# Performance work log

Measured on AMD Instinct MI355X. Metric: run time of the kernel, lower is better.

Reference implementation:

```python
import math
import jax, jax.numpy as jnp
from jax import lax
import numpy as np

D_MODEL = 1024
BATCH = 16
SEQ = 4096
DEPTH = 2
DEC_BATCH = 32
DEC_SEQ = 2048

GRID_W = 64
D_FF = 2816
C_A = 512
H_A = 8
N_A = 64
R_W = 64
R_A = 64
R_G = 128
LNX_EPS = 64e-5
C_B = 256
H_B = 4
N_B = 64
NA_KH = 8
NA_KW = 16
C_C = 256
H_C = 4
DQ = 32
DV = 64
Q_BLOCK = 128
RMS_EPS = 1e-6
SUBLN_EPS = 1e-5
RW_COLS = 3 * C_A + R_W + R_A + R_G
NA_COLS = 3 * C_B
DF_COLS = 3 * C_C
GATE_COLS = 3 * D_MODEL
IN_COLS = RW_COLS + NA_COLS + DF_COLS + GATE_COLS


def _rmsnorm(x, g, eps=RMS_EPS):
    x32 = x.astype(jnp.float32)
    y = x32 * lax.rsqrt(jnp.mean(x32 * x32, axis=-1, keepdims=True) + eps)
    return (y * g.astype(jnp.float32)).astype(x.dtype)


def _swiglu(x, w_gate, w_up, w_down):
    return (jax.nn.silu(x @ w_gate) * (x @ w_up)) @ w_down


def _wkv7_scan(r, decay, k, v, a, b, reverse):
    B, L, H, N = r.shape
    xs = tuple(jnp.moveaxis(t, 1, 0) for t in (r, decay, k, v, a, b))

    def step(S, inp):
        r_t, d_t, k_t, v_t, a_t, b_t = inp
        sa = jnp.einsum('bhvk,bhk->bhv', S, a_t)
        S = S * d_t[:, :, None, :] + sa[..., None] * b_t[:, :, None, :] + v_t[..., None] * k_t[:, :, None, :]
        return S, jnp.einsum('bhvk,bhk->bhv', S, r_t)

    S0 = jnp.zeros((B, H, N, N), jnp.float32)
    _, y = lax.scan(step, S0, xs, reverse=reverse)
    return jnp.moveaxis(y, 0, 1)


def _rwkv7_branch(z, mu, w0, w2, a0, a2, k_a, r_k, k_k, g2, lnx_g, lnx_b):
    B, L, _ = z.shape
    f32 = jnp.float32
    prev = jnp.pad(z, ((0, 0), (1, 0), (0, 0)))[:, :L]
    nxt = jnp.pad(z, ((0, 0), (0, 1), (0, 0)))[:, 1:]
    z = z + mu[0] * (prev - z) + mu[1] * (nxt - z)
    r, k, v, w_lo, a_lo, g_lo = jnp.split(
        z, [C_A, 2 * C_A, 3 * C_A, 3 * C_A + R_W, 3 * C_A + R_W + R_A], axis=-1)

    def heads(t):
        return t.astype(f32).reshape(B, L, H_A, N_A)

    r, k, v = heads(r), heads(k), heads(v)
    kk = k * k_k.astype(f32).reshape(H_A, N_A)
    kk = kk / jnp.maximum(jnp.sqrt(jnp.sum(kk * kk, axis=-1, keepdims=True)), 1e-12)
    wt = jnp.tanh(w_lo.astype(f32))
    a_lo = a_lo.astype(f32)

    def direction(d, reverse):
        w = -jax.nn.softplus(-(w0[d].astype(f32) + wt @ w2[d].astype(f32))) - 0.5
        decay = heads(jnp.exp(-jnp.exp(w)))
        a = heads(jax.nn.sigmoid(a0[d].astype(f32) + a_lo @ a2[d].astype(f32)))
        kd = k * (1.0 + (a - 1.0) * k_a[d].astype(f32).reshape(H_A, N_A))
        y = _wkv7_scan(r, decay, kd, v, -kk, kk * a, reverse)
        bonus = jnp.sum(r * kd * r_k[d].astype(f32), axis=-1, keepdims=True) * v
        return y, bonus

    y_f, bonus_f = direction(0, False)
    y_b, bonus_b = direction(1, True)
    y = y_f + y_b
    mean = jnp.mean(y, axis=-1, keepdims=True)
    var = jnp.mean(jnp.square(y - mean), axis=-1, keepdims=True)
    y = (y - mean) * lax.rsqrt(var + LNX_EPS)
    y = y.reshape(B, L, C_A) * lnx_g.astype(f32) + lnx_b.astype(f32) + (bonus_f + bonus_b).reshape(B, L, C_A)
    g = jax.nn.sigmoid(g_lo.astype(f32)) @ g2.astype(f32)
    return (y * g).astype(z.dtype)


def _neighbourhood_attention(q, k, v, rpb):
    B, L, H, N = q.shape
    f32 = jnp.float32
    rows = L // GRID_W
    kh = min(NA_KH, rows)
    qg = q.reshape(B, rows, GRID_W, H, N)
    kg = k.reshape(B, rows, GRID_W, H, N)
    vg = v.reshape(B, rows, GRID_W, H, N)
    cols = np.arange(GRID_W)
    col_idx = np.clip(cols - NA_KW // 2, 0, GRID_W - NA_KW)[:, None] + np.arange(NA_KW)[None, :]
    dc = col_idx - cols[:, None] + (NA_KW - 1)
    bias_c = jnp.transpose(rpb.astype(f32)[:, :, dc], (0, 2, 1, 3))
    scale = N ** -0.5

    def one_row(r):
        rs = jnp.clip(r - kh // 2, 0, rows - kh)
        k_win = lax.dynamic_slice_in_dim(kg, rs, kh, axis=1)[:, :, col_idx]
        v_win = lax.dynamic_slice_in_dim(vg, rs, kh, axis=1)[:, :, col_idx]
        q_r = lax.dynamic_index_in_dim(qg, r, axis=1, keepdims=False)
        s = jnp.einsum('bchn,bicjhn->bhcij', q_r, k_win, preferred_element_type=f32) * scale
        dr = rs + jnp.arange(kh) - r + (NA_KH - 1)
        s = s + jnp.take(bias_c, dr, axis=2)[None]
        p = jax.nn.softmax(s.reshape(B, H, GRID_W, kh * NA_KW), axis=-1).reshape(B, H, GRID_W, kh, NA_KW)
        return jnp.einsum('bhcij,bicjhn->bchn', p, v_win.astype(f32))

    out = lax.map(one_row, jnp.arange(rows))
    return jnp.transpose(out, (1, 0, 2, 3, 4)).reshape(B, L, H * N)


def _diff_attention(q, k, v, lam, lam_init, subln_g):
    B, L = q.shape[:2]
    f32 = jnp.float32
    nb = L // Q_BLOCK
    slopes = np.repeat(2.0 ** (-8.0 * np.arange(1, H_C + 1) / H_C), 2).astype(np.float32)
    pos = jnp.arange(L)
    qb = jnp.moveaxis(q.reshape(B, nb, Q_BLOCK, 2 * H_C, DQ), 1, 0)
    v32 = v.astype(f32)
    scale = DQ ** -0.5

    def one_block(args):
        q_blk, i = args
        s = jnp.einsum('bqgd,bkgd->bgqk', q_blk, k, preferred_element_type=f32) * scale
        qpos = i * Q_BLOCK + jnp.arange(Q_BLOCK)
        dist = jnp.abs(qpos[:, None] - pos[None, :]).astype(f32)
        s = s - slopes[:, None, None] * dist[None]
        p = jax.nn.softmax(s, axis=-1).reshape(B, H_C, 2, Q_BLOCK, L)
        attn = p[:, :, 0] - lam * p[:, :, 1]
        return jnp.einsum('bhqk,bkhd->bqhd', attn, v32)

    o = lax.map(one_block, (qb, jnp.arange(nb)))
    o = jnp.moveaxis(o, 0, 1).reshape(B, L, H_C, DV)
    o = o * lax.rsqrt(jnp.mean(o * o, axis=-1, keepdims=True) + SUBLN_EPS) * subln_g.astype(f32) * (1.0 - lam_init)
    return o.reshape(B, L, H_C * DV)


def _token_mixing(u, p, l):
    B, L, _ = u.shape
    f32 = jnp.float32
    proj = u @ p['w_in'][l]
    o1 = RW_COLS
    o2 = o1 + NA_COLS
    o3 = o2 + DF_COLS
    z_a, z_b, z_c, z_g = jnp.split(proj, [o1, o2, o3], axis=-1)
    y_a = _rwkv7_branch(z_a, p['rwkv_mu'][l], p['rwkv_w0'][l], p['rwkv_w2'][l], p['rwkv_a0'][l], p['rwkv_a2'][l],
                        p['rwkv_k_a'][l], p['rwkv_r_k'][l], p['rwkv_k_k'][l], p['rwkv_g2'][l],
                        p['rwkv_lnx_g'][l], p['rwkv_lnx_b'][l])
    qn, kn, vn = (t.reshape(B, L, H_B, N_B) for t in jnp.split(z_b, 3, axis=-1))
    y_b = _neighbourhood_attention(qn, kn, vn, p['na_rpb'][l]).astype(u.dtype)
    qd, kd, vd = jnp.split(z_c, 3, axis=-1)
    lam_init = 0.8 - 0.6 * math.exp(-0.3 * l)
    lp = p['diff_lam'][l].astype(f32)
    lam = jnp.exp(jnp.sum(lp[0] * lp[1])) - jnp.exp(jnp.sum(lp[2] * lp[3])) + lam_init
    y_c = _diff_attention(qd.reshape(B, L, 2 * H_C, DQ), kd.reshape(B, L, 2 * H_C, DQ),
                          vd.reshape(B, L, H_C, DV), lam, lam_init, p['diff_subln_g'][l]).astype(u.dtype)
    g_a, g_b, g_c = jnp.split(jax.nn.sigmoid(z_g), 3, axis=-1)
    m = g_a * (y_a @ p['p_a'][l]) + g_b * (y_b @ p['p_b'][l]) + g_c * (y_c @ p['p_c'][l])
    return m @ p['w_out'][l]


def _trunk(x, p):
    for l in range(DEPTH):
        x = x + 0.5 * _swiglu(_rmsnorm(x, p['ln_ffn1_g'][l]), p['ffn1_w_gate'][l], p['ffn1_w_up'][l], p['ffn1_w_down'][l])
        x = x + _token_mixing(_rmsnorm(x, p['ln_mix_g'][l]), p, l)
        x = x + 0.5 * _swiglu(_rmsnorm(x, p['ln_ffn2_g'][l]), p['ffn2_w_gate'][l], p['ffn2_w_up'][l], p['ffn2_w_down'][l])
    return _rmsnorm(x, p['final_g'])


def setup_inputs(seed: int = 0) -> dict:
    key = jax.random.key(seed)
    ks = list(jax.random.split(key, 48))
    f32 = jnp.float32

    def nrm(shape, scale):
        return scale * jax.random.normal(ks.pop(), shape, f32)

    def uni(shape, lo, hi):
        return jax.random.uniform(ks.pop(), shape, f32, lo, hi)

    return {
        'x_prompt': nrm((BATCH, SEQ, D_MODEL), 1.0),
        'x_sample': nrm((DEC_BATCH, DEC_SEQ, D_MODEL), 1.0),
        'ln_ffn1_g': 1.0 + nrm((DEPTH, D_MODEL), 0.1),
        'ffn1_w_gate': nrm((DEPTH, D_MODEL, D_FF), D_MODEL ** -0.5),
        'ffn1_w_up': nrm((DEPTH, D_MODEL, D_FF), D_MODEL ** -0.5),
        'ffn1_w_down': nrm((DEPTH, D_FF, D_MODEL), D_FF ** -0.5),
        'ln_mix_g': 1.0 + nrm((DEPTH, D_MODEL), 0.1),
        'w_in': nrm((DEPTH, D_MODEL, IN_COLS), D_MODEL ** -0.5),
        'rwkv_mu': uni((DEPTH, 2, RW_COLS), 0.0, 0.5),
        'rwkv_w0': uni((DEPTH, 2, C_A), -6.0, -1.0),
        'rwkv_w2': nrm((DEPTH, 2, R_W, C_A), 0.5 * R_W ** -0.5),
        'rwkv_a0': nrm((DEPTH, 2, C_A), 0.1),
        'rwkv_a2': nrm((DEPTH, 2, R_A, C_A), R_A ** -0.5),
        'rwkv_k_a': 1.0 + nrm((DEPTH, 2, C_A), 0.1),
        'rwkv_r_k': nrm((DEPTH, 2, H_A, N_A), 0.1),
        'rwkv_k_k': 0.85 + nrm((DEPTH, C_A), 0.05),
        'rwkv_g2': nrm((DEPTH, R_G, C_A), R_G ** -0.5),
        'rwkv_lnx_g': 1.0 + nrm((DEPTH, C_A), 0.1),
# ... rest of the reference not shown
```

## Files before the change

### kernel.hip

```cpp
#include <hip/hip_runtime.h>
#include <hip/hip_cooperative_groups.h>
#include <cstdio>
#include <cstdint>
namespace cg = cooperative_groups;

typedef unsigned short bf16_t;
typedef short bf16x8 __attribute__((ext_vector_type(8)));
typedef short s16x4 __attribute__((ext_vector_type(4)));
typedef float f32x4 __attribute__((ext_vector_type(4)));
typedef float f32x2 __attribute__((ext_vector_type(2)));
typedef unsigned u32x4 __attribute__((ext_vector_type(4)));
typedef unsigned u32x2 __attribute__((ext_vector_type(2)));
#define DI __device__ __forceinline__
#define MFMA16(a, b, c) __builtin_amdgcn_mfma_f32_16x16x32_bf16((a), (b), (c), 0, 0, 0)

constexpr int D = 1024, DFF = 2816, HT = 65536  , NLAYER = 2;
constexpr int ZC = 3328;
constexpr int INC = 6400;
constexpr int CA = 512;
constexpr float LOG2E = 1.4426950408889634f;

constexpr size_t WS_CTL = 0;
constexpr size_t WS_W = 4096;
constexpr size_t W_GU = 0;
constexpr size_t W_WD = W_GU + (size_t)2 * DFF * D;
constexpr size_t W_GU2 = W_WD + (size_t)D * DFF;
constexpr size_t W_WD2 = W_GU2 + (size_t)2 * DFF * D;
constexpr size_t W_IN = W_WD2 + (size_t)D * DFF;
constexpr size_t W_PA = W_IN + (size_t)INC * D;
constexpr size_t W_PB = W_PA + (size_t)D * 512;
constexpr size_t W_PC = W_PB + (size_t)D * 256;
constexpr size_t W_OUT = W_PC + (size_t)D * 256;
constexpr size_t W_G2 = W_OUT + (size_t)D * D;
constexpr size_t W_LAYER = W_G2 + (size_t)512 * 128;
constexpr size_t WS_XN = WS_W + 2 * W_LAYER * 2;
constexpr size_t WS_R = WS_XN + (size_t)HT * D * 2;
constexpr size_t WS_HID = WS_R;
constexpr size_t WS_Z = WS_R;
constexpr size_t WS_M = WS_R;
constexpr size_t WS_YF = WS_Z + (size_t)HT * ZC * 2;
constexpr size_t WS_YB = WS_YF + (size_t)HT * 512 * 2;
constexpr size_t WS_YN = WS_YB + (size_t)HT * 512 * 2;
constexpr size_t WS_YD = WS_YN + (size_t)HT * 256 * 2;
constexpr size_t WS_SG = WS_YD + (size_t)HT * 256 * 2;
constexpr size_t WS_BON = WS_SG + (size_t)HT * 128 * 2;
constexpr size_t WS_END = WS_BON + (size_t)2 * HT * 8 * 4;

struct Params {
  const float* in[31];
  float* out;
  unsigned char* ws;
};

typedef __bf16 bf16x2_t __attribute__((ext_vector_type(2)));
DI unsigned pack2(float lo, float hi) { const f32x2 v = {lo, hi}; const bf16x2_t b = __builtin_convertvector(v, bf16x2_t); return __builtin_bit_cast(unsigned, b); }
DI bf16_t f2bf(float x) { return (bf16_t)(pack2(x, x) & 0xffffu); }
DI float bf2f(bf16_t h) { return __uint_as_float(((unsigned)h) << 16); }
DI float lo2f(unsigned u) { return __uint_as_float(u << 16); }
DI float hi2f(unsigned u) { return __uint_as_float(u & 0xffff0000u); }
DI float xor16_sum(float v) { const auto r = __builtin_amdgcn_permlane16_swap(__float_as_uint(v), __float_as_uint(v), false, false); return __uint_as_float(r[0]) + __uint_as_float(r[1]); }
DI float xor32_sum(float v) { const auto r = __builtin_amdgcn_permlane32_swap(__float_as_uint(v), __float_as_uint(v), false, false); return __uint_as_float(r[0]) + __uint_as_float(r[1]); }
DI float xor16_max(float v) { const auto r = __builtin_amdgcn_permlane16_swap(__float_as_uint(v), __float_as_uint(v), false, false); return fmaxf(__uint_as_float(r[0]), __uint_as_float(r[1])); }
DI float xor32_max(float v) { const auto r = __builtin_amdgcn_permlane32_swap(__float_as_uint(v), __float_as_uint(v), false, false); return fmaxf(__uint_as_float(r[0]), __uint_as_float(r[1])); }
DI float fq_sum(float v) { return xor32_sum(xor16_sum(v)); }
DI float fq_max(float v) { return xor32_max(xor16_max(v)); }
DI float quad_sum(float v) {
  int t = __builtin_amdgcn_update_dpp(0, __float_as_int(v), 0xB1, 0xF, 0xF, true);
  v += __int_as_float(t);
  t = __builtin_amdgcn_update_dpp(0, __float_as_int(v), 0x4E, 0xF, 0xF, true);
  v += __int_as_float(t);
  return v;
}
DI float oct_sum(float v) {
  v = quad_sum(v);
  const int t = __builtin_amdgcn_update_dpp(0, __float_as_int(v), 0x141, 0xF, 0xF, true);
  return v + __int_as_float(t);
}
DI float row_sum16(float v) {
  v = oct_sum(v);
  const int t = __builtin_amdgcn_update_dpp(0, __float_as_int(v), 0x140, 0xF, 0xF, true);
  return v + __int_as_float(t);
}
DI float wave_sum(float v) { return fq_sum(row_sum16(v)); }
DI int otid() { int t = threadIdx.x; asm volatile("" : "+v"(t)); return t; }
DI float rcp_(float x) { return __builtin_amdgcn_rcpf(x); }
DI float sigmoidf_(float x) { return rcp_(1.0f + __expf(-x)); }

DI void convert_job(const float* __restrict__ src, int K, int N, bf16_t* __restrict__ dst, int mode, float* tile  ) {
  const int tid = otid();
  const int ntk = K / 64, ntn = N / 64, nt = ntk * ntn;
  for (int t = blockIdx.x; t < nt; t += gridDim.x) {
    const int tk = t / ntn, tn = t % ntn;
    const int k0 = tk * 64, n0 = tn * 64;
    __syncthreads();
#pragma unroll
    for (int i = 0; i < 8; ++i) {
      const int kk = (tid >> 6) + i * 8, nn = tid & 63;
      tile[kk * 65 + nn] = src[(size_t)(k0 + kk) * N + n0 + nn];
    }
    __syncthreads();
    const int nn = tid >> 3, kc = (tid & 7) * 8;
    const int n = n0 + nn;
    int row = n;
    if (mode == 1) row = (n >> 5) * 64 + (n & 31);
    else if (mode == 2) row = (n >> 5) * 64 + 32 + (n & 31);
    u32x4 pk;
#pragma unroll
    for (int i = 0; i < 4; ++i) pk[i] = pack2(tile[(kc + 2 * i) * 65 + nn], tile[(kc + 2 * i + 1) * 65 + nn]);
    *(u32x4*)(dst + (size_t)row * K + k0 + kc) = pk;
  }
}

DI void phase_convert(const Params& p, unsigned char* smem) {
  float* tile = (float*)smem;
  bf16_t* W = (bf16_t*)(p.ws + WS_W);
  for (int l = 0; l < NLAYER; ++l) {
    bf16_t* Wl = W + (size_t)l * W_LAYER;
    convert_job(p.in[3] + (size_t)l * D * DFF, D, DFF, Wl + W_GU, 1, tile);
    convert_job(p.in[4] + (size_t)l * D * DFF, D, DFF, Wl + W_GU, 2, tile);
    convert_job(p.in[5] + (size_t)l * DFF * D, DFF, D, Wl + W_WD, 0, tile);
    convert_job(p.in[27] + (size_t)l * D * DFF, D, DFF, Wl + W_GU2, 1, tile);
    convert_job(p.in[28] + (size_t)l * D * DFF, D, DFF, Wl + W_GU2, 2, tile);
    convert_job(p.in[29] + (size_t)l * DFF * D, DFF, D, Wl + W_WD2, 0, tile);
    convert_job(p.in[7] + (size_t)l * D * INC, D, INC, Wl + W_IN, 0, tile);
    convert_job(p.in[22] + (size_t)l * 512 * D, 512, D, Wl + W_PA, 0, tile);
    convert_job(p.in[23] + (size_t)l * 256 * D, 256, D, Wl + W_PB, 0, tile);
    convert_job(p.in[24] + (size_t)l * 256 * D, 256, D, Wl + W_PC, 0, tile);
    convert_job(p.in[25] + (size_t)l * D * D, D, D, Wl + W_OUT, 0, tile);
    convert_job(p.in[16] + (size_t)l * 128 * 512, 128, 512, Wl + W_G2, 0, tile);
  }
}

DI void phase_norm(const float* __restrict__ src, const float* __restrict__ gam, bf16_t* __restrict__ xn, float* __restrict__ fout) {
  const int tid_ = otid(), lane = tid_ & 63, w = tid_ >> 6;
  f32x4 g[4];
#pragma unroll
  for (int i = 0; i < 4; ++i) g[i] = *(const f32x4*)(gam + i * 256 + lane * 4);
  const int stride = gridDim.x * 8;
  auto ld = [&](f32x4 (&v)[4], int row) {
    if (row < HT) {
#pragma unroll
      for (int i = 0; i < 4; ++i) v[i] = *(const f32x4*)(src + (size_t)row * D + i * 256 + lane * 4);
    }
  };
  auto proc = [&](const f32x4 (&v)[4], int row) {
    float ss = 0.f;
#pragma unroll
    for (int i = 0; i < 4; ++i) ss += (v[i][0] * v[i][0] + v[i][1] * v[i][1]) + (v[i][2] * v[i][2] + v[i][3] * v[i][3]);
    ss = wave_sum(ss);
    const float rs = rsqrtf(ss * (1.0f / 1024.0f) + 1e-6f);
#pragma unroll
    for (int i = 0; i < 4; ++i) {
      const f32x4 y = v[i] * rs * g[i];
      if (fout) *(f32x4*)(fout + (size_t)row * D + i * 256 + lane * 4) = y;
      else *(uint2*)(xn + (size_t)row * D + i * 256 + lane * 4) = make_uint2(pack2(y[0], y[1]), pack2(y[2], y[3]));
    }
  };
  int t = blockIdx.x * 8 + w;
  f32x4 a[4], b[4];
  ld(a, t); ld(b, t + stride);
  for (; t < HT; t += 2 * stride) {
    f32x4 na[4], nb[4];
    ld(na, t + 2 * stride); ld(nb, t + 3 * stride);
    proc(a, t);
    if (t + stride < HT) proc(b, t + stride);
#pragma unroll
    for (int i = 0; i < 4; ++i) { a[i] = na[i]; b[i] = nb[i]; }
  }
}

constexpr int RS = 144;
typedef __attribute__((address_space(3))) unsigned lds_u32;
DI void glds16(const void* g, unsigned char* l) { __builtin_amdgcn_global_load_lds((const unsigned*)g, (lds_u32*)l, 16, 0, 0); }
template <int N> DI void wait_vm() { asm volatile("s_waitcnt vmcnt(%0)" :: "n"(N) : "memory"); }
template <int MT, int NT, int WR, int WC>
DI void gemm_block(const bf16_t* __restrict__ A, int lda, const bf16_t* __restrict__ B, int ldb, int K, f32x4 (&acc)[MT][NT], unsigned char* smem,
                   bool primed = false, const bf16_t* __restrict__ nA = nullptr, int nlda = 0, const bf16_t* __restrict__ nB = nullptr, int nldb = 0) {
  static_assert(WR * WC == 8, "8 waves");
  constexpr int AR = 16 * MT * WR, BR = 16 * NT * WC;
  constexpr int AB = AR * 128, BB = BR * 128, STG = AB + BB;
  constexpr int NA = AR * 8 / 512, NB = BR * 8 / 512;
  const int tid = otid(), lane = tid & 63, w = tid >> 6, wr = w / WC, wc = w % WC, fr = lane & 15, fq = lane >> 4;
  const int srow = tid >> 3, kch = (tid & 7) ^ ((tid >> 4) & 7);
  const unsigned voA = (unsigned)(srow * lda + kch * 8) * 2u, voB = (unsigned)(srow * ldb + kch * 8) * 2u;
  const char* Ab = (const char*)A;
  const char* Bb = (const char*)B;
  const int nk = K >> 6;
  if (!primed) {
#pragma unroll
    for (int i = 0; i < NA; ++i) glds16(Ab + (size_t)i * 128 * lda + voA, smem + (i * 512 + tid) * 16);
#pragma unroll
    for (int i = 0; i < NB; ++i) glds16(Bb + (size_t)i * 128 * ldb + voB, smem + AB + (i * 512 + tid) * 16);
  }
  const int sw = (fr >> 1) & 7;
  const unsigned lds_base = (unsigned)(size_t)(__attribute__((address_space(3))) unsigned char*)smem;
  const unsigned a_row = (wr * 16 * MT + fr) * 128, b_row = AB + (wc * 16 * NT + fr) * 128;
  for (int kt = 0; kt < nk; ++kt) {
    wait_vm<0>();
    __builtin_amdgcn_s_barrier();
    if (kt + 1 < nk) {
      unsigned char* sn = smem + ((kt + 1) & 1) * STG;
      const int ko = (kt + 1) * 64;
#pragma unroll
      for (int i = 0; i < NA; ++i) glds16(Ab + ((size_t)i * 128 * lda + ko * 2) + voA, sn + (i * 512 + tid) * 16);
#pragma unroll
      for (int i = 0; i < NB; ++i) glds16(Bb + ((size_t)i * 128 * ldb + ko * 2) + voB, sn + AB + (i * 512 + tid) * 16);
    } else if (nA) {
      const unsigned nvoA = (unsigned)(srow * nlda + kch * 8) * 2u, nvoB = (unsigned)(srow * nldb + kch * 8) * 2u;
#pragma unroll
      for (int i = 0; i < NA; ++i) glds16((const char*)nA + (size_t)i * 128 * nlda + nvoA, smem + (i * 512 + tid) * 16);
#pragma unroll
      for (int i = 0; i < NB; ++i) glds16((const char*)nB + (size_t)i * 128 * nldb + nvoB, smem + AB + (i * 512 + tid) * 16);
    }
    const unsigned stb = lds_base + (kt & 1) * STG;
#pragma unroll
    for (int ks = 0; ks < 2; ++ks) {
      const unsigned co = ((ks * 4 + fq) ^ sw) * 16;
      const unsigned sa = stb + a_row + co, sb = stb + b_row + co;
      bf16x8 af[4], bfr[NT];
#pragma unroll
      for (int n = 0; n < NT; ++n) asm volatile("ds_read_b128 %0, %1 offset:%2" : "=v"(bfr[n]) : "v"(sb), "n"(n * 2048) : "memory");
#pragma unroll
      for (int mg = 0; mg < MT / 4; ++mg) {
#pragma unroll
        for (int m = 0; m < 4; ++m) asm volatile("ds_read_b128 %0, %1 offset:%2" : "=v"(af[m]) : "v"(sa), "n"((mg * 4 + m) * 2048) : "memory");
        if (mg == 0) {
#pragma unroll
          for (int n = 0; n < NT; ++n) asm volatile("s_waitcnt lgkmcnt(%1)" : "+v"(bfr[n]) : "n"(4 + NT - 1 - n) : "memory");
        }
#pragma unroll
        for (int m = 0; m < 4; ++m) {
          asm volatile("s_waitcnt lgkmcnt(%1)" : "+v"(af[m]) : "n"(3 - m) : "memory");
#pragma unroll
          for (int n = 0; n < NT; ++n) acc[mg * 4 + m][n] = MFMA16(bfr[n], af[m], acc[mg * 4 + m][n]);
        }
      }
    }
  }
  if (!nA) __syncthreads();
}

template <int MT, int NT>
DI void zero_acc(f32x4 (&acc)[MT][NT]) {
#pragma unroll
  for (int m = 0; m < MT; ++m)
#pragma unroll
    for (int n = 0; n < NT; ++n) acc[m][n] = (f32x4){0.f, 0.f, 0.f, 0.f};
}

DI void tile_coords(int id, int nN, int& pm, int& pn) {
  const int band = id / (16 * nN), r = id % (16 * nN);
  pm = band * 16 + (r & 15); pn = r >> 4;
}

DI void phase_ffn_up(const bf16_t* __restrict__ xn, const bf16_t* __restrict__ gu, bf16_t* __restrict__ hid, unsigned char* smem) {
  const int tid_ = otid(), lane = tid_ & 63, w = tid_ >> 6, wr = w >> 2, wc = w & 3, fr = lane & 15, fq = lane >> 4;
  constexpr int nN = 2 * DFF / 256, nM = HT / 256;
  for (int id = blockIdx.x; id < nM * nN; id += gridDim.x) {
    int pm, pn; tile_coords(id, nN, pm, pn);
    f32x4 acc[8][4]; zero_acc(acc);
    {
      const int idn = id + gridDim.x; int pm2 = 0, pn2 = 0; const bool hn = idn < nM * nN; if (hn) tile_coords(idn, nN, pm2, pn2);
      gemm_block<8, 4, 2, 4>(xn + (size_t)pm * 256 * D, D, gu + (size_t)pn * 256 * D, D, D, acc, smem, id != (int)blockIdx.x,
                             hn ? xn + (size_t)pm2 * 256 * D : nullptr, D, gu + (size_t)pn2 * 256 * D, D);
    }
    const int hc0 = (pn * 4 + wc) * 32 + fq * 4;
#pragma unroll
    for (int m = 0; m < 8; ++m) {
      const size_t row = (size_t)pm * 256 + wr * 128 + m * 16 + fr;
#pragma unroll
      for (int n = 0; n < 2; ++n) {
        float h[4];
#pragma unroll
        for (int j = 0; j < 4; ++j) { const float g = acc[m][n][j], u = acc[m][n + 2][j]; h[j] = g * rcp_(1.0f + __expf(-g)) * u; }
        *(uint2*)(hid + row * DFF + hc0 + n * 16) = make_uint2(pack2(h[0], h[1]), pack2(h[2], h[3]));
      }
    }
  }
}

DI void phase_gemm_resid(const bf16_t* __restrict__ A, int K, const bf16_t* __restrict__ Bt, const float* __restrict__ xin, float* __restrict__ xout, float alpha, unsigned char* smem) {
  const int tid_ = otid(), lane = tid_ & 63, w = tid_ >> 6, wr = w >> 2, wc = w & 3, fr = lane & 15, fq = lane >> 4;
  constexpr int nN = D / 256, nM = HT / 256;
  for (int id = blockIdx.x; id < nM * nN; id += gridDim.x) {
    int pm, pn; tile_coords(id, nN, pm, pn);
    f32x4 acc[8][4]; zero_acc(acc);
    {
      const int idn = id + gridDim.x; int pm2 = 0, pn2 = 0; const bool hn = idn < nM * nN; if (hn) tile_coords(idn, nN, pm2, pn2);
      gemm_block<8, 4, 2, 4>(A + (size_t)pm * 256 * K, K, Bt + (size_t)pn * 256 * K, K, K, acc, smem, id != (int)blockIdx.x,
                             hn ? A + (size_t)pm2 * 256 * K : nullptr, K, Bt + (size_t)pn2 * 256 * K, K);
    }
#pragma unroll
    for (int m = 0; m < 8; ++m) {
      const size_t row = (size_t)pm * 256 + wr * 128 + m * 16 + fr;
#pragma unroll
      for (int n = 0; n < 4; ++n) {
        const size_t o = row * D + pn * 256 + wc * 64 + n * 16 + fq * 4;
        const f32x4 x = *(const f32x4*)(xin + o);
        *(f32x4*)(xout + o) = x + alpha * acc[m][n];
      }
    }
  }
}

DI void phase_proj(const bf16_t* __restrict__ xn, const bf16_t* __restrict__ wint, bf16_t* __restrict__ z, unsigned char* smem) {
  const int tid_ = otid(), lane = tid_ & 63, w = tid_ >> 6, wr = w >> 2, wc = w & 3, fr = lane & 15, fq = lane >> 4;
  constexpr int nN = ZC / 256, nM = HT / 256;
  for (int id = blockIdx.x; id < nM * nN; id += gridDim.x) {
    int pm, pn; tile_coords(id, nN, pm, pn);
    f32x4 acc[8][4]; zero_acc(acc);
    {
      const int idn = id + gridDim.x; int pm2 = 0, pn2 = 0; const bool hn = idn < nM * nN; if (hn) tile_coords(idn, nN, pm2, pn2);
      gemm_block<8, 4, 2, 4>(xn + (size_t)pm * 256 * D, D, wint + (size_t)pn * 256 * D, D, D, acc, smem, id != (int)blockIdx.x,
                             hn ? xn + (size_t)pm2 * 256 * D : nullptr, D, wint + (size_t)pn2 * 256 * D, D);
    }
#pragma unroll
    for (int m = 0; m < 8; ++m) {
      const size_t row = (size_t)pm * 256 + wr * 128 + m * 16 + fr;
#pragma unroll
      for (int n = 0; n < 4; ++n) {
        const f32x4 a = acc[m][n];
        *(uint2*)(z + row * ZC + pn * 256 + wc * 64 + n * 16 + fq * 4) = make_uint2(pack2(a[0], a[1]), pack2(a[2], a[3]));
      }
    }
  }
}
// ... 276 lines not shown
#pragma unroll
      for (int j = 0; j < 4; ++j) {
        const int tt = fq * 4 + j;
        const float x = w0c + aw[j];
        const float yv = -x;
        const float sp = fmaxf(yv, 0.f) + __logf(1.0f + __expf(-fabsf(yv)));
        const float e = __expf(-sp - 0.5f);
        const float dcy = __expf(-e);
        const float a = sigmoidf_(a0c + aa[j]);
        const float k = VK[tt * 64 + cB], kk = VA[tt * 64 + cB];
        VD[tt * 64 + cB] = dcy;
        VK[tt * 64 + cB] = k * (1.0f + (a - 1.0f) * kac);
        VA[tt * 64 + cB] = -kk;
        VB[tt * 64 + cB] = kk * a;
      }
    }
    __syncthreads();
    float pc[4];
#pragma unroll
    for (int i = 0; i < 4; ++i) { const int tt = w * 4 + i; pc[i] = VR[tt * 64 + cA] * VK[tt * 64 + cA] * rkc; }
#pragma unroll
    for (int i = 0; i < 4; ++i) {
      const int tt = w * 4 + i;
      const float s = wave_sum(pc[i]);
      if (lane == 0) BO[tt] = s;
    }
    {
      struct VA_ { f32x4 A0, A1; f32x2 V; };
      auto loada = [&](VA_& q, int off, int voff) {
        q.A0 = *(const f32x4*)(VA + off); q.A1 = *(const f32x4*)(VA + off + 4);
        q.V = *(const f32x2*)(VV + voff);
      };
      auto stepf = [&](const VA_& c, VA_& nx, int off, int voff, int offn, int voffn, bool has_next) {
        const f32x4 D0 = *(const f32x4*)(VD + off), D1 = *(const f32x4*)(VD + off + 4);
        const f32x4 B0 = *(const f32x4*)(VB + off), B1 = *(const f32x4*)(VB + off + 4);
        const f32x4 K0 = *(const f32x4*)(VK + off), K1 = *(const f32x4*)(VK + off + 4);
        const f32x4 R0 = *(const f32x4*)(VR + off), R1 = *(const f32x4*)(VR + off + 4);
        if (has_next) loada(nx, offn, voffn);
        const f32x2 a[4] = {{c.A0[0], c.A0[1]}, {c.A0[2], c.A0[3]}, {c.A1[0], c.A1[1]}, {c.A1[2], c.A1[3]}};
        const f32x2 d[4] = {{D0[0], D0[1]}, {D0[2], D0[3]}, {D1[0], D1[1]}, {D1[2], D1[3]}};
        const f32x2 bb[4] = {{B0[0], B0[1]}, {B0[2], B0[3]}, {B1[0], B1[1]}, {B1[2], B1[3]}};
        const f32x2 kk[4] = {{K0[0], K0[1]}, {K0[2], K0[3]}, {K1[0], K1[1]}, {K1[2], K1[3]}};
        const f32x2 rr[4] = {{R0[0], R0[1]}, {R0[2], R0[3]}, {R1[0], R1[1]}, {R1[2], R1[3]}};
        const f32x2 p0 = (S0[0] * a[0] + S0[1] * a[1]) + (S0[2] * a[2] + S0[3] * a[3]);
        const f32x2 p1 = (S1[0] * a[0] + S1[1] * a[1]) + (S1[2] * a[2] + S1[3] * a[3]);
        const float sa0 = oct_sum(p0[0] + p0[1]);
        const float sa1 = oct_sum(p1[0] + p1[1]);
        f32x2 y0a = {0.f, 0.f}, y0b = {0.f, 0.f}, y1a = {0.f, 0.f}, y1b = {0.f, 0.f};
#pragma unroll
        for (int i = 0; i < 4; ++i) {
          const f32x2 n0 = S0[i] * d[i] + (sa0 * bb[i] + c.V[0] * kk[i]);
          const f32x2 n1 = S1[i] * d[i] + (sa1 * bb[i] + c.V[1] * kk[i]);
          S0[i] = n0; S1[i] = n1;
          if (i & 1) { y0b += n0 * rr[i]; y1b += n1 * rr[i]; } else { y0a += n0 * rr[i]; y1a += n1 * rr[i]; }
        }
        const f32x2 y0 = y0a + y0b, y1 = y1a + y1b;
        const float ys0 = oct_sum(y0[0] + y0[1]), ys1 = oct_sum(y1[0] + y1[1]);
        *(f32x2*)(YO + voff) = (f32x2){ys0, ys1};
      };
      const int dstep = dir ? -64 : 64;
      int off = (dir ? 15 * 64 : 0) + kq * 8, voff = (dir ? 15 * 64 : 0) + v0;
      VA_ X, Y;
      loada(X, off, voff);
#pragma unroll 1
      for (int it2 = 0; it2 < 8; ++it2) {
        stepf(X, Y, off, voff, off + dstep, voff + dstep, true);
        stepf(Y, X, off + dstep, voff + dstep, off + 2 * dstep, voff + 2 * dstep, it2 < 7);
        off += 2 * dstep; voff += 2 * dstep;
      }
    }
  }
  __syncthreads();
  output(tc_prev);
  __syncthreads();
}

template <int MODE>
DI void item_attn(const Params& p, int l, int L, int b, int h, int qi, const bf16_t* __restrict__ z, bf16_t* __restrict__ yo, unsigned char* smem, unsigned char* smc) {
  const int tid = otid() & 255, lane = tid & 63, w = tid >> 6, fr = lane & 15, fq = lane >> 4;
  unsigned char* KV0 = (MODE == 1) ? smc : smem;
  constexpr int NLD = (MODE == 1) ? 1 : 2;
  const int t5 = (MODE == 1) ? (tid + (int)(smem - smc) / 256) : tid;
  const int vkey = (MODE == 1) ? (t5 & 63) : lane, vdc0 = (MODE == 1) ? (t5 >> 6) : 2 * w;
  float* RPB = (float*)(smem + 256 * RS);
  const size_t tok0 = (size_t)b * L;
  const int rows = L / 64;
  const int qcol = (MODE == 0 ? 1792 : 2560) + h * 64, kcol = qcol + 256, vcol = qcol + 512;
  const int ntile = (MODE == 0) ? 8 : rows;
  int rs = 0;
  if (MODE == 0) { rs = qi - 4; rs = rs < 0 ? 0 : (rs > rows - 8 ? rows - 8 : rs); }
  const int qc = w * 16 + fr;
  const size_t qtok = tok0 + (size_t)qi * 64 + qc;
  bf16x8 qf[2];
#pragma unroll
  for (int ks = 0; ks < 2; ++ks) qf[ks] = *(const bf16x8*)(z + qtok * ZC + qcol + ks * 32 + fq * 8);
  float lam = 0.f, lam_init = 0.f;
  if (MODE == 0) {
    __syncthreads();
    const float* rp = p.in[19] + ((size_t)l * 4 + h) * 465;
    for (int i = tid; i < 465; i += 256) RPB[i] = rp[i];
  } else {
    const float* lp = p.in[20] + (size_t)l * 128;
    float v1 = 0.f, v2 = 0.f;
    if (lane < 32) { v1 = lp[lane] * lp[32 + lane]; v2 = lp[64 + lane] * lp[96 + lane]; }
    v1 = wave_sum(v1); v2 = wave_sum(v2);
    lam_init = 0.8f - 0.6f * __expf(-0.3f * (float)l);
    lam = __expf(v1) - __expf(v2) + lam_init;
  }
  u32x4 rk[NLD], rv[NLD];
  auto load_tile = [&](int it) {
    const size_t kt0 = tok0 + (size_t)((MODE == 0) ? (rs + it) : it) * 64;
#pragma unroll
    for (int i = 0; i < NLD; ++i) {
      const int q = t5 + i * 256;
      rk[i] = *(const u32x4*)(z + (kt0 + (q >> 3)) * ZC + kcol + (q & 7) * 8);
      rv[i] = *(const u32x4*)(z + (kt0 + vkey) * ZC + vcol + (vdc0 + i) * 8);
    }
  };
  auto store_tile = [&](int buf) {
    unsigned char* KSw = KV0 + buf * (128 * RS);
    unsigned char* VTw = KSw + 64 * RS;
#pragma unroll
    for (int i = 0; i < NLD; ++i) {
      const int q = t5 + i * 256;
      *(u32x4*)(KSw + (q >> 3) * RS + (q & 7) * 16) = rk[i];
#pragma unroll
      for (int e = 0; e < 8; ++e) {
        const unsigned vwd = rv[i][e >> 1];
        const bf16_t val = (bf16_t)((e & 1) ? (vwd >> 16) : (vwd & 0xffffu));
        *(bf16_t*)(VTw + ((vdc0 + i) * 8 + e) * RS + vkey * 2) = val;
      }
    }
  };
  load_tile(0);
  store_tile(0);
  if (ntile > 1) load_tile(1);
  constexpr int NS = (MODE == 0) ? 1 : 2;
  f32x4 o[NS][4];
  float mrun[NS], lrun[NS];
#pragma unroll
  for (int s = 0; s < NS; ++s) { mrun[s] = -1e30f; lrun[s] = 0.f;
#pragma unroll
    for (int dt = 0; dt < 4; ++dt) o[s][dt] = (f32x4){0.f, 0.f, 0.f, 0.f}; }
  const float slope2 = (MODE == 1) ? exp2f(-2.0f * (float)(h + 1)) * LOG2E : 0.f;
  const float sc2 = (MODE == 0) ? 0.125f * LOG2E : 0.17677669529663687f * LOG2E;
  const int qpos = qi * 64 + qc;
  const float dbase = (float)(fq * 4 - qpos);
  int cs = qc - 8; cs = cs < 0 ? 0 : (cs > 48 ? 48 : cs);
  for (int it = 0; it < ntile; ++it) {
    __syncthreads();
    if (it + 1 < ntile) store_tile((it + 1) & 1);
    if (it + 2 < ntile) load_tile(it + 2);
    const unsigned char* KS = KV0 + (it & 1) * (128 * RS);
    const unsigned char* VT = KS + 64 * RS;
    f32x4 s[NS][4];
#pragma unroll
    for (int kt = 0; kt < 4; ++kt) {
      const bf16x8 k0 = *(const bf16x8*)(KS + (kt * 16 + fr) * RS + fq * 16);
      const bf16x8 k1 = *(const bf16x8*)(KS + (kt * 16 + fr) * RS + 64 + fq * 16);
      const f32x4 zf = {0.f, 0.f, 0.f, 0.f};
      if (MODE == 0) { s[0][kt] = MFMA16(k0, qf[0], zf); s[0][kt] = MFMA16(k1, qf[1], s[0][kt]); }
      else { s[0][kt] = MFMA16(k0, qf[0], zf); s[NS - 1][kt] = MFMA16(k1, qf[1], zf); }
    }
    float alpha[NS];
    float mx[NS];
#pragma unroll
    for (int sh = 0; sh < NS; ++sh) mx[sh] = -1e30f;
    if (MODE == 0) {
#pragma unroll
      for (int kt = 0; kt < 4; ++kt)
#pragma unroll
        for (int j = 0; j < 4; ++j) {
          const int kj = kt * 16 + fq * 4 + j;
          const bool valid = (kj >= cs) && (kj < cs + 16);
          int dc = kj - qc + 15; dc = dc < 0 ? 0 : (dc > 30 ? 30 : dc);
          const int dr = rs + it - qi + 7;
          const float t2 = valid ? (s[0][kt][j] * sc2 + RPB[dr * 31 + dc] * LOG2E) : -1e30f;
          s[0][kt][j] = t2;
          mx[0] = fmaxf(mx[0], t2);
        }
    } else {
      const float d0 = dbase + (float)(it * 64);
#pragma unroll
      for (int kt = 0; kt < 4; ++kt)
#pragma unroll
        for (int j = 0; j < 4; ++j) {
          const float ad = slope2 * fabsf(d0 + (float)(kt * 16 + j));
#pragma unroll
          for (int sh = 0; sh < NS; ++sh) {
            const float t2 = s[sh][kt][j] * sc2 - ad;
            s[sh][kt][j] = t2;
            mx[sh] = fmaxf(mx[sh], t2);
          }
        }
    }
#pragma unroll
    for (int sh = 0; sh < NS; ++sh) {
      float m1 = mx[sh];
      m1 = fq_max(m1);
      const float mn = fmaxf(mrun[sh], m1);
      alpha[sh] = __builtin_amdgcn_exp2f(mrun[sh] - mn);
      mrun[sh] = mn;
      float ps = 0.f;
#pragma unroll
      for (int kt = 0; kt < 4; ++kt)
#pragma unroll
        for (int j = 0; j < 4; ++j) { const float pe = __builtin_amdgcn_exp2f(s[sh][kt][j] - mn); s[sh][kt][j] = pe; ps += pe; }
      lrun[sh] = lrun[sh] * alpha[sh] + ps;
#pragma unroll
      for (int dt = 0; dt < 4; ++dt) o[sh][dt] = o[sh][dt] * alpha[sh];
    }
#pragma unroll
    for (int i2 = 0; i2 < 2; ++i2) {
      bf16x8 pfr[NS];
#pragma unroll
      for (int sh = 0; sh < NS; ++sh) {
        const unsigned u0 = pack2(s[sh][2 * i2][0], s[sh][2 * i2][1]), u1 = pack2(s[sh][2 * i2][2], s[sh][2 * i2][3]);
        const unsigned u2 = pack2(s[sh][2 * i2 + 1][0], s[sh][2 * i2 + 1][1]), u3 = pack2(s[sh][2 * i2 + 1][2], s[sh][2 * i2 + 1][3]);
        const u32x4 u = {u0, u1, u2, u3};
        pfr[sh] = __builtin_bit_cast(bf16x8, u);
      }
#pragma unroll
      for (int dt = 0; dt < 4; ++dt) {
        const u32x2 va = *(const u32x2*)(VT + (dt * 16 + fr) * RS + (32 * i2 + fq * 4) * 2);
        const u32x2 vb = *(const u32x2*)(VT + (dt * 16 + fr) * RS + (32 * i2 + 16 + fq * 4) * 2);
        const u32x4 vu = {va[0], va[1], vb[0], vb[1]};
        const bf16x8 vf = __builtin_bit_cast(bf16x8, vu);
#pragma unroll
        for (int sh = 0; sh < NS; ++sh) o[sh][dt] = MFMA16(vf, pfr[sh], o[sh][dt]);
      }
    }
  }
  float linv[NS];
#pragma unroll
  for (int sh = 0; sh < NS; ++sh) { float lt = lrun[sh]; lt = fq_sum(lt); linv[sh] = rcp_(lt); }
  if (MODE == 0) {
#pragma unroll
    for (int dt = 0; dt < 4; ++dt) {
      const f32x4 r = o[0][dt] * linv[0];
      *(uint2*)(yo + qtok * 256 + h * 64 + dt * 16 + fq * 4) = make_uint2(pack2(r[0], r[1]), pack2(r[2], r[3]));
    }
  } else {
    f32x4 r[4];
    float ss = 0.f;
#pragma unroll
    for (int dt = 0; dt < 4; ++dt) {
      r[dt] = o[0][dt] * linv[0] - lam * (o[NS - 1][dt] * linv[NS - 1]);
      ss += r[dt][0] * r[dt][0] + r[dt][1] * r[dt][1] + r[dt][2] * r[dt][2] + r[dt][3] * r[dt][3];
    }
    ss = fq_sum(ss);
    const float rn = rsqrtf(ss * (1.0f / 64.0f) + 1e-5f) * (1.0f - lam_init);
    const float* sg = p.in[21] + (size_t)l * 64;
#pragma unroll
    for (int dt = 0; dt < 4; ++dt) {
      const f32x4 g = *(const f32x4*)(sg + dt * 16 + fq * 4);
      const f32x4 q = r[dt] * rn * g;
      *(uint2*)(yo + qtok * 256 + h * 64 + dt * 16 + fq * 4) = make_uint2(pack2(q[0], q[1]), pack2(q[2], q[3]));
    }
  }
}

DI void phase_mixers(const Params& p, int l, int half, unsigned* counter, unsigned char* smem) {
  const int L = half ? 2048 : 4096, nseq = HT / L, rows = L / 64;
  const bf16_t* z = (const bf16_t*)(p.ws + WS_Z);
  bf16_t* yf = (bf16_t*)(p.ws + WS_YF);
  bf16_t* yb = (bf16_t*)(p.ws + WS_YB);
  bf16_t* yn = (bf16_t*)(p.ws + WS_YN);
  bf16_t* yd = (bf16_t*)(p.ws + WS_YD);
  bf16_t* sg = (bf16_t*)(p.ws + WS_SG);
  float* bon = (float*)(p.ws + WS_BON);
  const int n_scan = nseq * 16, n_diff = nseq * 4 * rows, n_na = nseq * rows * 4, n_sg = HT / 256;
  const int total = n_scan + n_diff + n_na + n_sg;
  const int hf = __builtin_amdgcn_readfirstlane(otid() >> 8);
  unsigned char* sm = smem + hf * 65536;
  __shared__ int s_item;
  for (;;) {
    __syncthreads();
    if (threadIdx.x == 0) s_item = (int)atomicAdd(counter, 1u);
    __syncthreads();
    int it = 2 * s_item + hf;
    if (it >= total) break;
    if (it < n_scan) {
      const int dir = it & 1, h = (it >> 1) & 7, b = it >> 4;
      item_scan(p, l, L, b, h, dir, z, dir ? yb : yf, bon + (size_t)dir * HT * 8, sm);
      continue;
    }
    it -= n_scan;
    if (it < n_diff) {
      const int qb = it % rows, h = (it / rows) & 3, b = it / (rows * 4);
      item_attn<1>(p, l, L, b, h, qb, z, yd, sm, smem);
      continue;
    }
    it -= n_diff;
    if (it < n_na) {
      const int r = it % rows, h = (it / rows) & 3, b = it / (rows * 4);
      item_attn<0>(p, l, L, b, h, r, z, yn, sm, smem);
      continue;
    }
    it -= n_na;
    item_sg(p, l, L, it, z, sg);
  }
}

__global__ void __launch_bounds__(512, 2) fwd_megakernel(Params p) {
  cg::grid_group grid = cg::this_grid();
  __shared__ __attribute__((aligned(16))) unsigned char smem[131072];
  bf16_t* W = (bf16_t*)(p.ws + WS_W);
  bf16_t* xn = (bf16_t*)(p.ws + WS_XN);
  bf16_t* hid = (bf16_t*)(p.ws + WS_HID);
  bf16_t* z = (bf16_t*)(p.ws + WS_Z);
  bf16_t* mo = (bf16_t*)(p.ws + WS_M);
  unsigned* ctl = (unsigned*)(p.ws + WS_CTL);

  phase_convert(p, smem);
  grid.sync();
  for (int half = 0; half < 2; ++half) {
    const float* xin = p.in[half];
    float* x = p.out + (size_t)half * HT * D;
    const int L = half ? 2048 : 4096;
    for (int l = 0; l < NLAYER; ++l) {
      const bf16_t* Wl = W + (size_t)l * W_LAYER;
      const float* xsrc = (l == 0) ? xin : x;
      phase_norm(xsrc, p.in[2] + (size_t)l * D, xn, nullptr);
      grid.sync();
      phase_ffn_up(xn, Wl + W_GU, hid, smem);
      grid.sync();
      phase_gemm_resid(hid, DFF, Wl + W_WD, xsrc, x, 0.5f, smem);
      grid.sync();
      phase_norm(x, p.in[6] + (size_t)l * D, xn, nullptr);
      grid.sync();
      phase_proj(xn, Wl + W_IN, z, smem);
      grid.sync();
      phase_mixers(p, l, half, ctl + (half * NLAYER + l) * 16, smem);
      grid.sync();
      phase_ya(p, l, L, (const bf16_t*)(p.ws + WS_SG), Wl + W_G2, z, (bf16_t*)(p.ws + WS_YF), (const bf16_t*)(p.ws + WS_YB), (const float*)(p.ws + WS_BON), smem);
      grid.sync();
      phase_merge(xn, Wl, (const bf16_t*)(p.ws + WS_YF), (const bf16_t*)(p.ws + WS_YN), (const bf16_t*)(p.ws + WS_YD), mo, smem);
      grid.sync();
      phase_gemm_resid(mo, D, Wl + W_OUT, x, x, 1.0f, smem);
      grid.sync();
      phase_norm(x, p.in[26] + (size_t)l * D, xn, nullptr);
      grid.sync();
      phase_ffn_up(xn, Wl + W_GU2, hid, smem);
      grid.sync();
      phase_gemm_resid(hid, DFF, Wl + W_WD2, x, x, 0.5f, smem);
      grid.sync();
    }
    phase_norm(x, p.in[30], nullptr, x);
    grid.sync();
  }
}

extern "C" void kernel_launch(void* const* d_in, const int* in_sizes, int n_in, void* d_out, int out_size, void* d_ws, size_t ws_size, hipStream_t stream) {
  static int grid_blocks = 0;
  if (!grid_blocks) {
    int dev = 0, cus = 0, per_cu = 0;
    (void)hipGetDevice(&dev);
    (void)hipDeviceGetAttribute(&cus, hipDeviceAttributeMultiprocessorCount, dev);
    (void)hipOccupancyMaxActiveBlocksPerMultiprocessor(&per_cu, fwd_megakernel, 512, 0);
    if (per_cu < 1) per_cu = 1;
    if (per_cu > 1) per_cu = 1;
    grid_blocks = cus * per_cu;
    if (ws_size < WS_END) fprintf(stderr, "kernel_launch: workspace too small: need %zu have %zu\n", (size_t)WS_END, ws_size);
  }
  (void)hipMemsetAsync((char*)d_ws + WS_CTL, 0, 4096, stream);
  Params p{};
  for (int i = 0; i < 31; ++i) p.in[i] = (const float*)d_in[i];
  p.out = (float*)d_out;
  p.ws = (unsigned char*)d_ws;
  void* args[] = {&p};
  hipError_t e = hipLaunchCooperativeKernel((void*)fwd_megakernel, dim3(grid_blocks), dim3(512), args, 0, stream);
  if (e != hipSuccess) fprintf(stderr, "cooperative launch failed: %s (grid %d)\n", hipGetErrorString(e), grid_blocks);
}
```

Before: 25.91 ms.

## Replace cooperative grid.sync with hierarchical per-XCD atomic barrier

Swaps the cooperative-groups grid barriers between megakernel phases for a custom two-level barrier. Blocks first arrive on a per-XCD counter, then one leader per XCD arrives on a global counter and releases its local group through a per-XCD generation word. The aim is to cut cross-die atomic traffic and barrier latency across the roughly 26 syncs per launch. The cost is hand-written fence and ordering logic, a spin timeout fallback, and a larger control region that is zeroed each launch.

```diff
diff --git a/kernel.hip b/kernel.hip
--- a/kernel.hip
+++ b/kernel.hip
@@ -21,7 +21,9 @@
 constexpr float LOG2E = 1.4426950408889634f;
 
 constexpr size_t WS_CTL = 0;
-constexpr size_t WS_W = 4096;
+constexpr size_t WS_BAR = 4096;
+constexpr size_t WS_CTL_BYTES = 32768;
+constexpr size_t WS_W = WS_CTL_BYTES;
 constexpr size_t W_GU = 0;
 constexpr size_t W_WD = W_GU + (size_t)2 * DFF * D;
 constexpr size_t W_GU2 = W_WD + (size_t)D * DFF;
@@ -904,6 +906,67 @@
   }
 }
 
+#define XB_TMO      128
+#define XB_XCNT(j)  (256  + 64 * (j))
+#define XB_XSUB(j)  (1280 + 64 * (j))
+#define XB_XGEN(j)  (2304 + 64 * (j))
+#define XB_TOP      3328
+#define XB_TOPGEN   3392
+#define XB_SPIN_CAP (1u << 18)
+#define LAS __attribute__((address_space(3)))
+DI unsigned xb_ld(unsigned* p)              { return __hip_atomic_load(p, __ATOMIC_RELAXED, __HIP_MEMORY_SCOPE_AGENT); }
+DI unsigned xb_add(unsigned* p, unsigned v) { return __hip_atomic_fetch_add(p, v, __ATOMIC_RELAXED, __HIP_MEMORY_SCOPE_AGENT); }
+DI unsigned xb_xcc_id() { return (unsigned)__builtin_amdgcn_s_getreg((3 << 11) | 20) & 0xFu; }
+#define XB_SPIN(cond, bar) do { unsigned _sp = 0; while (cond) { __builtin_amdgcn_s_sleep(1); \
+    if ((++_sp & 255u) == 0u) { if (xb_ld(&(bar)[XB_TMO])) break; if (_sp > XB_SPIN_CAP) { atomicAdd(&(bar)[XB_TMO], 1u); break; } } } } while (0)
+struct XcdBarrier { unsigned* bar; unsigned x; volatile LAS unsigned* st; };
+DI XcdBarrier xcd_barrier_post(unsigned* bar, volatile LAS unsigned* st) {
+  XcdBarrier b; b.bar = bar; b.x = xb_xcc_id(); b.st = st;
+  if (threadIdx.x == 0) (void)xb_add(&bar[XB_XCNT(b.x)], 1u);
+  return b;
+}
+DI void xcd_barrier_complete(unsigned* bar, unsigned x, unsigned& nloc, unsigned& nx) {
+  const unsigned G = gridDim.x * gridDim.y * gridDim.z;
+  unsigned sum, cnt, mine, sp = 0u;
+  for (;;) {
+    sum = 0u; cnt = 0u; mine = 0u;
+#pragma unroll
+    for (unsigned j = 0; j < 16; ++j) { const unsigned c = xb_ld(&bar[XB_XCNT(j)]); sum += c; cnt += (c > 0u) ? 1u : 0u; mine = (j == x) ? c : mine; }
+    if (sum == G) break;
+    __builtin_amdgcn_s_sleep(1);
+    if ((++sp & 255u) == 0u) { if (xb_ld(&bar[XB_TMO])) break; if (sp > XB_SPIN_CAP) { atomicAdd(&bar[XB_TMO], 1u); break; } }
+  }
+  nloc = mine > 0u ? mine : 1u; nx = cnt > 0u ? cnt : 1u;
+}
+DI void xcd_barrier(const XcdBarrier& b) {
+  asm volatile("s_waitcnt vmcnt(0)" ::: "memory");
+  __syncthreads();
+  if (threadIdx.x == 0) {
+    unsigned* bar = b.bar;
+    __builtin_amdgcn_s_waitcnt(0);
+    unsigned nloc = b.st[0], nx = b.st[1];
+    if (nloc == 0u) { xcd_barrier_complete(bar, b.x, nloc, nx); b.st[0] = nloc; b.st[1] = nx; }
+    const unsigned old = xb_add(&bar[XB_XSUB(b.x)], 1u);
+    const unsigned gen = old / nloc;
+    if (old + 1u == (gen + 1u) * nloc) {
+      __builtin_amdgcn_fence(__ATOMIC_RELEASE, "agent");
+      asm volatile("s_waitcnt vmcnt(0)" ::: "memory");
+      const unsigned og = xb_add(&bar[XB_TOP], 1u);
+      const unsigned tg = og / nx;
+      if (og + 1u == (tg + 1u) * nx) xb_add(&bar[XB_TOPGEN], 1u);
+      else XB_SPIN(xb_ld(&bar[XB_TOPGEN]) == tg, bar);
+      __builtin_amdgcn_fence(__ATOMIC_ACQUIRE, "agent");
+      xb_add(&bar[XB_XGEN(b.x)], 1u);
+      asm volatile("s_waitcnt vmcnt(0)" ::: "memory");
+    } else {
+      XB_SPIN(xb_ld(&bar[XB_XGEN(b.x)]) == gen, bar);
+      __builtin_amdgcn_fence(__ATOMIC_ACQUIRE, "agent");
+      asm volatile("s_waitcnt vmcnt(0)" ::: "memory");
+    }
+  }
+  __syncthreads();
+}
+
 __global__ void __launch_bounds__(512, 2) fwd_megakernel(Params p) {
   cg::grid_group grid = cg::this_grid();
   __shared__ __attribute__((aligned(16))) unsigned char smem[131072];
@@ -913,6 +976,10 @@
   bf16_t* z = (bf16_t*)(p.ws + WS_Z);
   bf16_t* mo = (bf16_t*)(p.ws + WS_M);
   unsigned* ctl = (unsigned*)(p.ws + WS_CTL);
+  __shared__ uint4 xb_words;
+  if (threadIdx.x == 0) xb_words = make_uint4(0u, 0u, 0u, 0u);
+  __syncthreads();
+  const XcdBarrier xb = xcd_barrier_post((unsigned*)(p.ws + WS_BAR), (volatile LAS unsigned*)&xb_words);
 
   phase_convert(p, smem);
   grid.sync();
@@ -924,32 +991,32 @@
       const bf16_t* Wl = W + (size_t)l * W_LAYER;
       const float* xsrc = (l == 0) ? xin : x;
       phase_norm(xsrc, p.in[2] + (size_t)l * D, xn, nullptr);
-      grid.sync();
+      xcd_barrier(xb);
       phase_ffn_up(xn, Wl + W_GU, hid, smem);
-      grid.sync();
+      xcd_barrier(xb);
       phase_gemm_resid(hid, DFF, Wl + W_WD, xsrc, x, 0.5f, smem);
-      grid.sync();
+      xcd_barrier(xb);
       phase_norm(x, p.in[6] + (size_t)l * D, xn, nullptr);
-      grid.sync();
+      xcd_barrier(xb);
       phase_proj(xn, Wl + W_IN, z, smem);
-      grid.sync();
+      xcd_barrier(xb);
       phase_mixers(p, l, half, ctl + (half * NLAYER + l) * 16, smem);
-      grid.sync();
+      xcd_barrier(xb);
       phase_ya(p, l, L, (const bf16_t*)(p.ws + WS_SG), Wl + W_G2, z, (bf16_t*)(p.ws + WS_YF), (const bf16_t*)(p.ws + WS_YB), (const float*)(p.ws + WS_BON), smem);
-      grid.sync();
+      xcd_barrier(xb);
       phase_merge(xn, Wl, (const bf16_t*)(p.ws + WS_YF), (const bf16_t*)(p.ws + WS_YN), (const bf16_t*)(p.ws + WS_YD), mo, smem);
-      grid.sync();
+      xcd_barrier(xb);
       phase_gemm_resid(mo, D, Wl + W_OUT, x, x, 1.0f, smem);
-      grid.sync();
+      xcd_barrier(xb);
       phase_norm(x, p.in[26] + (size_t)l * D, xn, nullptr);
-      grid.sync();
+      xcd_barrier(xb);
       phase_ffn_up(xn, Wl + W_GU2, hid, smem);
-      grid.sync();
+      xcd_barrier(xb);
       phase_gemm_resid(hid, DFF, Wl + W_WD2, x, x, 0.5f, smem);
-      grid.sync();
+      xcd_barrier(xb);
     }
     phase_norm(x, p.in[30], nullptr, x);
-    grid.sync();
+    xcd_barrier(xb);
   }
 }
 
@@ -965,7 +1032,7 @@
     grid_blocks = cus * per_cu;
     if (ws_size < WS_END) fprintf(stderr, "kernel_launch: workspace too small: need %zu have %zu\n", (size_t)WS_END, ws_size);
   }
-  (void)hipMemsetAsync((char*)d_ws + WS_CTL, 0, 4096, stream);
+  (void)hipMemsetAsync((char*)d_ws + WS_CTL, 0, WS_CTL_BYTES, stream);
   Params p{};
   for (int i = 0; i < 31; ++i) p.in[i] = (const float*)d_in[i];
   p.out = (float*)d_out;
```

Result: faster. 25.08 ms (-3.2%).
